# Kernel optimization log

Hardware: AMD Instinct MI355X
Metric: run time of the kernel (lower is better)

Reference implementation:

```python
import math
import jax, jax.numpy as jnp
from jax import lax
import numpy as np

D_MODEL = 1024
BATCH = 32
SEQ = 256
DEPTH = 4
DEC_BATCH = 2
DEC_SEQ = 4096
PAST_LEN = 512

GRID_W = 64
EPS = 1e-6
Q_BLOCK = 128
ROPE_BASE = 10000.0

CHUNK = 128
SG_WIDTH = 512
SG_GROUPS = 8
SG_GROUP_DIM = SG_WIDTH // SG_GROUPS
DIFF_HEADS = 4
DIFF_HEAD_DIM = 64
DIFF_WIDTH = DIFF_HEADS * 2 * DIFF_HEAD_DIM
NA_HEADS = 8
NA_HEAD_DIM = 64
NA_WIDTH = NA_HEADS * NA_HEAD_DIM
NA_WIN_R = 8
NA_WIN_C = 16
FNET_GROUPS = 4
FNET_WIDTH = D_MODEL
FNET_GROUP_DIM = FNET_WIDTH // FNET_GROUPS

N_BRANCH = 4
IN_SIZES = (SG_WIDTH, SG_WIDTH, SG_WIDTH,
            DIFF_WIDTH, DIFF_WIDTH, DIFF_WIDTH, DIFF_WIDTH,
            NA_WIDTH, NA_WIDTH, NA_WIDTH, NA_WIDTH,
            FNET_WIDTH, N_BRANCH * D_MODEL)
IN_WIDTH = sum(IN_SIZES)
IN_SPLITS = tuple(int(v) for v in np.cumsum(IN_SIZES)[:-1])


def rms_norm(x, g):
    xf = x.astype(jnp.float32)
    y = xf * lax.rsqrt(jnp.mean(xf * xf, axis=-1, keepdims=True) + EPS)
    return (y * g.astype(jnp.float32)).astype(x.dtype)


def axial_rope(x, n_tokens):
    dh = x.shape[-1]
    half = dh // 2
    nf = half // 2
    t = jnp.arange(n_tokens)
    row = (t // GRID_W).astype(jnp.float32)
    col = (t % GRID_W).astype(jnp.float32)
    inv = ROPE_BASE ** (-jnp.arange(nf, dtype=jnp.float32) / nf)

    def rot(xp, pos):
        ang = pos[:, None] * inv[None, :]
        cos = jnp.cos(ang)[None, :, None, None, :]
        sin = jnp.sin(ang)[None, :, None, None, :]
        x1, x2 = xp[..., :nf], xp[..., nf:]
        return jnp.concatenate([x1 * cos - x2 * sin, x2 * cos + x1 * sin], axis=-1)

    xf = x.astype(jnp.float32)
    return jnp.concatenate([rot(xf[..., :half], row), rot(xf[..., half:], col)], axis=-1).astype(x.dtype)


def _query_blocks(q):
    b, sq = q.shape[:2]
    return jnp.moveaxis(q.reshape((b, sq // Q_BLOCK, Q_BLOCK) + q.shape[2:]), 1, 0)


def _merge_blocks(o):
    o = jnp.moveaxis(o, 0, 1)
    return o.reshape((o.shape[0], o.shape[1] * o.shape[2]) + o.shape[3:])


def diff_attention(q, k, v, lam):
    scale = DIFF_HEAD_DIM ** -0.5

    def block(qb):
        s = jnp.einsum('bqhmd,bkhmd->bhmqk', qb, k, preferred_element_type=jnp.float32) * scale
        p = jax.nn.softmax(s, axis=-1)
        a = p[:, :, 0] - lam * p[:, :, 1]
        return jnp.einsum('bhqk,bkhe->bqhe', a.astype(v.dtype), v)

    return _merge_blocks(lax.map(block, _query_blocks(q)))


def context_attention(q, k, v):
    scale = q.shape[-1] ** -0.5

    def block(qb):
        s = jnp.einsum('bqhd,bkhd->bhqk', qb, k, preferred_element_type=jnp.float32) * scale
        p = jax.nn.softmax(s, axis=-1).astype(v.dtype)
        return jnp.einsum('bhqk,bkhd->bqhd', p, v)

    return _merge_blocks(lax.map(block, _query_blocks(q)))


def neighbourhood_attention(q, k, v, ck, cv, rpb):
    b, s, h, dh = q.shape
    rows = s // GRID_W
    kr = min(NA_WIN_R, rows)
    scale = dh ** -0.5
    r = jnp.arange(rows)
    r0 = jnp.clip(r - kr // 2, 0, rows - kr)
    row_idx = r0[:, None] + jnp.arange(kr)[None, :]
    c = jnp.arange(GRID_W)
    c0 = jnp.clip(c - NA_WIN_C // 2, 0, GRID_W - NA_WIN_C)
    in_win = (c[None, :] >= c0[:, None]) & (c[None, :] < c0[:, None] + NA_WIN_C)

    qg = q.reshape(b, rows, GRID_W, h, dh)
    kg = k.reshape(b, rows, GRID_W, h, dh)[:, row_idx]
    vg = v.reshape(b, rows, GRID_W, h, dh)[:, row_idx]

    s_loc = jnp.einsum('brqhd,brjkhd->brhqjk', qg, kg, preferred_element_type=jnp.float32) * scale
    dr = row_idx - r[:, None]
    dc = jnp.clip(c[None, :] - c[:, None], -(NA_WIN_C - 1), NA_WIN_C - 1)
    bias = rpb[:, dr[:, :, None, None] + NA_WIN_R - 1, dc[None, None] + NA_WIN_C - 1]
    bias = jnp.transpose(bias, (1, 0, 3, 2, 4)).astype(jnp.float32)
    s_loc = jnp.where(in_win[None, None, None, :, None, :], s_loc + bias[None], -jnp.inf)
    s_loc = s_loc.reshape(b, rows, h, GRID_W, kr * GRID_W)

    s_ctx = jnp.einsum('brqhd,bkhd->brhqk', qg, ck, preferred_element_type=jnp.float32) * scale
    p = jax.nn.softmax(jnp.concatenate([s_loc, s_ctx], axis=-1), axis=-1).astype(v.dtype)
    p_loc = p[..., :kr * GRID_W].reshape(b, rows, h, GRID_W, kr, GRID_W)
    p_ctx = p[..., kr * GRID_W:]
    out = (jnp.einsum('brhqjk,brjkhd->brqhd', p_loc, vg)
           + jnp.einsum('brhqk,bkhd->brqhd', p_ctx, cv))
    return out.reshape(b, s, h, dh)


def spatial_gating(u, v, g_v, w_s, b_s):
    b, l, _ = v.shape
    vn = rms_norm(v, g_v).reshape(b, l // CHUNK, CHUNK, SG_GROUPS, SG_GROUP_DIM)
    s = jnp.einsum('gpq,bnqgc->bnpgc', w_s, vn) + b_s.T[None, None, :, :, None]
    return u * s.reshape(b, l, SG_WIDTH)


def fourier_mix(h):
    b, l, _ = h.shape
    hg = h.astype(jnp.float32).reshape(b, l, FNET_GROUPS, FNET_GROUP_DIM)
    f = jnp.fft.fft2(hg, axes=(1, 3), norm='ortho').real
    return f.reshape(b, l, FNET_WIDTH).astype(h.dtype)


def trunk_layer(x, cond, l, lp, ctx):
    (w_mod, b_mod, g_pre, g_post, w_in, sg_norm_g, sg_w, sg_b, lq1, lk1, lq2, lk2, subln_g, rpb,
     p_sg, p_diff, p_na, p_fnet, w_o) = lp
    b, s, _ = x.shape
    shift, scale, gate = jnp.split(jax.nn.silu(cond) @ w_mod + b_mod, 3, axis=-1)
    h = rms_norm(x, g_pre) * (1 + scale) + shift
    (sg_u, sg_v, sg_gate, dq, dk, dv, d_gate, nq, nk, nv, n_gate, f_gate, merge) = jnp.split(
        h @ w_in, IN_SPLITS, axis=-1)

    y_sg = spatial_gating(sg_u, sg_v, sg_norm_g, sg_w, sg_b)

    dq = dq.reshape(b, s, DIFF_HEADS, 2, DIFF_HEAD_DIM)
    dk = dk.reshape(b, s, DIFF_HEADS, 2, DIFF_HEAD_DIM)
    dv = dv.reshape(b, s, DIFF_HEADS, 2 * DIFF_HEAD_DIM)
    nq = nq.reshape(b, s, NA_HEADS, NA_HEAD_DIM)
    nk = nk.reshape(b, s, NA_HEADS, NA_HEAD_DIM)
    nv = nv.reshape(b, s, NA_HEADS, NA_HEAD_DIM)
    lam_init = 0.8 - 0.6 * math.exp(-0.3 * l)
    lam = (jnp.exp(jnp.sum(lq1.astype(jnp.float32) * lk1.astype(jnp.float32)))
           - jnp.exp(jnp.sum(lq2.astype(jnp.float32) * lk2.astype(jnp.float32))) + lam_init)

    if ctx is None:
        new_ctx = (dk.reshape(b, s, DIFF_HEADS, 2 * DIFF_HEAD_DIM), dv, nk, nv)
        y_diff = diff_attention(dq, dk, dv, lam)
        y_na = context_attention(nq, nk, nv)
    else:
        ck_d, cv_d, ck_n, cv_n = ctx
        n_ctx = ck_d.shape[1]
        dq = axial_rope(dq, s)
        dk = axial_rope(dk, s)
        k_all = jnp.concatenate([dk, ck_d.reshape(b, n_ctx, DIFF_HEADS, 2, DIFF_HEAD_DIM)], axis=1)
        v_all = jnp.concatenate([dv, cv_d], axis=1)
        y_diff = diff_attention(dq, k_all, v_all, lam)
        y_na = neighbourhood_attention(nq, nk, nv, ck_n, cv_n, rpb)
        new_ctx = None

    y_diff = (rms_norm(y_diff, subln_g) * (1 - lam_init)).reshape(b, s, DIFF_WIDTH)
    y_na = y_na.reshape(b, s, NA_WIDTH)
    y_f = fourier_mix(h)

    g = jax.nn.sigmoid(merge.reshape(b, s, N_BRANCH, D_MODEL))
    mixed = (g[..., 0, :] * ((y_sg * jax.nn.silu(sg_gate)) @ p_sg)
             + g[..., 1, :] * ((y_diff * jax.nn.silu(d_gate)) @ p_diff)
             + g[..., 2, :] * ((y_na * jax.nn.silu(n_gate)) @ p_na)
             + g[..., 3, :] * ((y_f * jax.nn.silu(f_gate)) @ p_fnet))
    out = rms_norm(mixed @ w_o, g_post)
    return x + gate * out, new_ctx


def setup_inputs(seed: int = 0) -> dict:
    key = jax.random.key(seed)
    ks = jax.random.split(key, 32)
    D = D_MODEL

    def nrm(k, shape, s):
        return jax.random.normal(k, shape, jnp.float32) * s

    return {
        "x_prompt": nrm(ks[0], (BATCH, SEQ, D), 1.0),
        "x_sample": nrm(ks[1], (DEC_BATCH, DEC_SEQ, D), 1.0),
        "cache_diff_k": nrm(ks[2], (DEC_BATCH, DEPTH, PAST_LEN, DIFF_HEADS, 2 * DIFF_HEAD_DIM), 1.0),
        "cache_diff_v": nrm(ks[3], (DEC_BATCH, DEPTH, PAST_LEN, DIFF_HEADS, 2 * DIFF_HEAD_DIM), 1.0),
        "cache_na_k": nrm(ks[4], (DEC_BATCH, DEPTH, PAST_LEN, NA_HEADS, NA_HEAD_DIM), 1.0),
        "cache_na_v": nrm(ks[5], (DEC_BATCH, DEPTH, PAST_LEN, NA_HEADS, NA_HEAD_DIM), 1.0),
        "c": nrm(ks[6], (DEC_BATCH, D), 1.0),
        "c_ctx": nrm(ks[7], (D,), 1.0),
        "w_mod": nrm(ks[8], (DEPTH, D, 3 * D), 0.5 * D ** -0.5),
        "b_mod": nrm(ks[9], (DEPTH, 3 * D), 0.02),
        "g_pre": 1.0 + nrm(ks[10], (DEPTH, D), 0.02),
        "g_post": 1.0 + nrm(ks[11], (DEPTH, D), 0.02),
        "w_in": nrm(ks[12], (DEPTH, D, IN_WIDTH), D ** -0.5),
        "sg_norm_g": 1.0 + nrm(ks[13], (DEPTH, SG_WIDTH), 0.02),
        "sg_w": nrm(ks[14], (DEPTH, SG_GROUPS, CHUNK, CHUNK), CHUNK ** -0.5),
        "sg_b": 1.0 + nrm(ks[15], (DEPTH, SG_GROUPS, CHUNK), 0.1),
        "diff_lam_q1": nrm(ks[16], (DEPTH, DIFF_HEAD_DIM), 0.1),
        "diff_lam_k1": nrm(ks[17], (DEPTH, DIFF_HEAD_DIM), 0.1),
        "diff_lam_q2": nrm(ks[18], (DEPTH, DIFF_HEAD_DIM), 0.1),
        "diff_lam_k2": nrm(ks[19], (DEPTH, DIFF_HEAD_DIM), 0.1),
        "diff_subln_g": 1.0 + nrm(ks[20], (DEPTH, 2 * DIFF_HEAD_DIM), 0.02),
        "na_rpb": nrm(ks[21], (DEPTH, NA_HEADS, 2 * NA_WIN_R - 1, 2 * NA_WIN_C - 1), 0.02),
        "w_proj_sg": nrm(ks[22], (DEPTH, SG_WIDTH, D), SG_WIDTH ** -0.5),
        "w_proj_diff": nrm(ks[23], (DEPTH, DIFF_WIDTH, D), DIFF_WIDTH ** -0.5),
        "w_proj_na": nrm(ks[24], (DEPTH, NA_WIDTH, D), NA_WIDTH ** -0.5),
        "w_proj_fnet": nrm(ks[25], (DEPTH, FNET_WIDTH, D), FNET_WIDTH ** -0.5),
        "w_out": nrm(ks[26], (DEPTH, D, D), D ** -0.5),
    }


def reference(x_prompt, x_sample, cache_diff_k, cache_diff_v, cache_na_k, cache_na_v, c, c_ctx,
              w_mod, b_mod, g_pre, g_post, w_in, sg_norm_g, sg_w, sg_b,
              diff_lam_q1, diff_lam_k1, diff_lam_q2, diff_lam_k2, diff_subln_g, na_rpb,
              w_proj_sg, w_proj_diff, w_proj_na, w_proj_fnet, w_out):
    y_p = x_prompt
    y_s = x_sample
    cond_s = c[:, None, :]
    dk_list, dv_list, nk_list, nv_list = [], [], [], []
    for l in range(DEPTH):
        lp = (w_mod[l], b_mod[l], g_pre[l], g_post[l], w_in[l], sg_norm_g[l], sg_w[l], sg_b[l],
              diff_lam_q1[l], diff_lam_k1[l], diff_lam_q2[l], diff_lam_k2[l], diff_subln_g[l], na_rpb[l],
              w_proj_sg[l], w_proj_diff[l], w_proj_na[l], w_proj_fnet[l], w_out[l])
        y_p, (ndk, ndv, nnk, nnv) = trunk_layer(y_p, c_ctx, l, lp, None)
        dk_list.append(ndk)
        dv_list.append(ndv)
        nk_list.append(nnk)
        nv_list.append(nnv)
        y_s, _ = trunk_layer(y_s, cond_s, l, lp,
# ... rest of the reference not shown
```

## Files before the change

### kernel.hip

```cpp
#include <hip/hip_runtime.h>
#include <hip/hip_cooperative_groups.h>
#include <cstdio>
#include <cstdint>
namespace cg = cooperative_groups;

#define LAS __attribute__((address_space(3)))
typedef unsigned short bf16_t;
typedef short bf16x8 __attribute__((ext_vector_type(8)));
typedef short s16x4 __attribute__((ext_vector_type(4)));
typedef float f32x4 __attribute__((ext_vector_type(4)));
typedef float f32x16 __attribute__((ext_vector_type(16)));
typedef unsigned u32x4 __attribute__((ext_vector_type(4)));
typedef unsigned u32x2 __attribute__((ext_vector_type(2)));

constexpr int DM = 1024, TOK = 16384, TCTX = 8192, NIN = 10752, LDACT = 9216, LDY = 2560;
constexpr int A_SGU = 0, A_SGG = 512, A_DQ = 1024, A_DK = 1536, A_DG = 2048, A_NQ = 2560, A_NK = 3072, A_NG = 3584, A_FG = 4096, A_MG = 5120;
constexpr int Y_SG = 0, Y_D = 512, Y_NA = 1024, Y_F = 1536;
constexpr float EPSN = 1e-6f;
constexpr float QSCALE = 0.125f * 1.4426950408889634f;
constexpr float LOG2E = 1.4426950408889634f;
constexpr int NTHR = 512;
constexpr int LDS_BYTES = 155648;

constexpr size_t MiB = 1u << 20;
constexpr size_t WS_WIN = 0;
constexpr size_t WS_WP = 21 * MiB;
constexpr size_t WS_WO = 26 * MiB;
constexpr size_t WS_CSL = 28 * MiB;
constexpr size_t WS_CDK = 92 * MiB, WS_CDVT = 96 * MiB, WS_CNK = 100 * MiB, WS_CNVT = 104 * MiB;
constexpr size_t WS_SMALL = 108 * MiB;
constexpr size_t WS_CS256 = WS_SMALL, WS_CSP256 = WS_SMALL + 256 * 1024, WS_ROPE = WS_SMALL + 512 * 1024, WS_RPB = WS_SMALL + 576 * 1024,
                 WS_MOD = WS_SMALL + 704 * 1024, WS_SGW = WS_SMALL + 1 * MiB;
constexpr size_t WS_ACT = 112 * MiB;
constexpr size_t WS_R1 = 400 * MiB;
constexpr size_t WS_R2 = 464 * MiB;
constexpr size_t WS_R3 = 528 * MiB;
constexpr size_t WS_YCAT = 576 * MiB;
constexpr size_t WS_END = 656 * MiB;

struct Params {
    const float* in[27];
    float* out;
    unsigned char* ws;
};
typedef const __attribute__((address_space(4))) Params* KP;
enum { I_XP = 0, I_XS, I_CDK, I_CDV, I_CNK, I_CNV, I_C, I_CCTX, I_WMOD, I_BMOD, I_GPRE, I_GPOST, I_WIN, I_SGNG, I_SGW, I_SGB,
       I_LQ1, I_LK1, I_LQ2, I_LK2, I_SUBLN, I_RPB, I_PSG, I_PDIFF, I_PNA, I_PFNET, I_WOUT };

__device__ __forceinline__ unsigned f2bf(float f) { unsigned u = __builtin_bit_cast(unsigned, f); return (u + 0x7fffu + ((u >> 16) & 1u)) >> 16; }
typedef float f32x2_t __attribute__((ext_vector_type(2))); typedef __bf16 bf16x2_t __attribute__((ext_vector_type(2)));
__device__ __forceinline__ unsigned pk2(float lo, float hi) { f32x2_t v = {lo, hi}; bf16x2_t b = __builtin_convertvector(v, bf16x2_t); return __builtin_bit_cast(unsigned, b); }
__device__ __forceinline__ float bf2f(unsigned short b) { return __builtin_bit_cast(float, (unsigned)b << 16); }
__device__ __forceinline__ float bflo(unsigned w) { return __builtin_bit_cast(float, w << 16); }
__device__ __forceinline__ float bfhi(unsigned w) { return __builtin_bit_cast(float, w & 0xffff0000u); }
__device__ __forceinline__ float wave_sum(float v) {
#pragma unroll
    for (int o = 1; o < 64; o <<= 1) v += __shfl_xor(v, o);
    return v;
}
constexpr float LOG2E_ = 1.4426950408889634f;
__device__ __forceinline__ float fexp2(float x) { return __builtin_amdgcn_exp2f(x); }
__device__ __forceinline__ float sigmoidf_(float x) { return __builtin_amdgcn_rcpf(1.0f + __builtin_amdgcn_exp2f(-LOG2E_ * x)); }
__device__ __forceinline__ float einvsig_(float x) { return 1.0f + __builtin_amdgcn_exp2f(-LOG2E_ * x); }
__device__ __forceinline__ float siluf_(float x) { return x * __builtin_amdgcn_rcpf(1.0f + __builtin_amdgcn_exp2f(-LOG2E_ * x)); }
__device__ __forceinline__ int ltid() { int t = threadIdx.x; asm volatile("" : "+v"(t)); return t; }
#if defined(__HIP_DEVICE_COMPILE__)
__device__ __forceinline__ KP kparams() { KP p = (KP)__builtin_amdgcn_kernarg_segment_ptr(); asm volatile("" : "+s"(p)); return p; }
#endif
#if defined(__HIP_DEVICE_COMPILE__)
#define KPARAMS const KP PP = kparams(); const Params P = *PP
#else
#define KPARAMS const Params P{}
#endif
__device__ __forceinline__ unsigned char* lws(const Params& P) { unsigned char* w = P.ws; asm volatile("" : "+s"(w)); return w; }
__device__ __forceinline__ int lbid() { int b = blockIdx.x; asm volatile("" : "+s"(b)); return b; }
__device__ __forceinline__ int crow(int r, int hi) { return (r & 3) + 8 * (r >> 2) + 4 * hi; }

namespace pg8 {
constexpr int BM = 256, BK = 64, HALF = 128, HTB = HALF * BK * 2, STAGE_BYTES = 8 * HTB;
__device__ __forceinline__ int lds_byte(int r, int c) { const int st = (r >> 4) * 2 + (c >> 5), rr = r & 15, cc = c & 31, ob = rr * 64 + cc * 2; return st * 1024 + (ob ^ (((ob >> 9) & 1) << 5)); }
__device__ __forceinline__ int perm32(int rho) { const int n = rho >> 4, i = rho & 15; return 8 * (i >> 2) + 4 * n + (i & 3); }
__device__ __forceinline__ void stage_rc(int b, int& R, int& C) { const int st = b / 1024, sb = b % 1024, swz = sb ^ (((sb >> 9) & 1) << 5); R = (st >> 1) * 16 + swz / 64; C = (st & 1) * 32 + (swz % 64) / 2; }
struct Unit { int pm, pn, x; };

template <class Job, class Epi>
__device__ __forceinline__ void gemm_phase(LAS unsigned char* lds, const Job& J, const Epi& E) {
    const int tid = ltid(), wid = __builtin_amdgcn_readfirstlane(tid >> 6), lane = tid & 63, wr = wid >> 2, wc = wid & 3, fr = lane & 15, fq = lane >> 4;
    const int K = J.K, nt = K / BK;
    unsigned voffA[2], voffB[2];
#pragma unroll
    for (int i = 0; i < 2; ++i) { int R, C; stage_rc(tid * 16 + i * 8192, R, C);
        const int Rb = (R & ~31) + perm32(R & 31);
        voffA[i] = (unsigned)(R * J.lda + C) * 2u; voffB[i] = (unsigned)(Rb * J.ldb + C) * 2u; }
    const size_t kstep = (size_t)(BK * 2);
    const size_t hstepA = (size_t)HALF * J.lda * 2, hstepB = (size_t)HALF * J.ldb * 2;
    const unsigned ldsw = (unsigned)wid * 1024u;
    const int aoff = lds_byte(wr * 64 + fr, fq * 8), boff = lds_byte(wc * 32 + fr, fq * 8);
#define PG8_SA(b, h) (((b) * 2 + (h)) * HTB)
#define PG8_SB(b, h) ((4 + (b) * 2 + (h)) * HTB)
#define PG8_STAGE(bufoff, gbase, voff) do { _Pragma("unroll") for (int _i = 0; _i < 2; ++_i) \
        __builtin_amdgcn_global_load_lds((const unsigned*)((const char*)(gbase) + (voff)[_i]), (LAS unsigned*)(lds + (bufoff) + ldsw + _i * 8192), 16, 0, 0); } while (0)
#define PG8_LDA(dst, b, h) do { _Pragma("unroll") for (int m = 0; m < 4; ++m) _Pragma("unroll") for (int k = 0; k < 2; ++k) dst[m][k] = *(const LAS bf16x8*)(lds + PG8_SA(b, h) + aoff + m * 2048 + k * 1024); } while (0)
#define PG8_LDB(dst, b, h) do { _Pragma("unroll") for (int n = 0; n < 2; ++n) _Pragma("unroll") for (int k = 0; k < 2; ++k) dst[n][k] = *(const LAS bf16x8*)(lds + PG8_SB(b, h) + boff + n * 2048 + k * 1024); } while (0)
#define PG8_MMA(ai, bj, At, Bt) do { __builtin_amdgcn_s_setprio(1); _Pragma("unroll") for (int m = 0; m < 4; ++m) _Pragma("unroll") for (int n = 0; n < 2; ++n) _Pragma("unroll") for (int k = 0; k < 2; ++k) \
        acc[ai][bj][m][n] = __builtin_amdgcn_mfma_f32_16x16x32_bf16(Bt[n][k], At[m][k], acc[ai][bj][m][n], 0, 0, 0); __builtin_amdgcn_s_setprio(0); } while (0)
#define PG8_WAIT_V(n) asm volatile("s_waitcnt vmcnt(" #n ")" ::: "memory")
#define PG8_WAIT_L(n) asm volatile("s_waitcnt lgkmcnt(" #n ")" ::: "memory")
#define PG8_BAR __builtin_amdgcn_s_barrier()
// ... 7 lines not shown
        for (int b = 0; b < 2; ++b)
#pragma unroll
            for (int m = 0; m < 4; ++m)
#pragma unroll
                for (int n = 0; n < 2; ++n) acc[a][b][m][n] = (f32x4){0.f, 0.f, 0.f, 0.f};
    bf16x8 At[4][2], B0[2][2], B1[2][2];
    const char* cA; const char* cB;
    J.ptrs(cur, cA, cB);
    PG8_STAGE(PG8_SB(0, 0), cB, voffB); PG8_STAGE(PG8_SB(0, 1), cB + hstepB, voffB); PG8_STAGE(PG8_SA(0, 0), cA, voffA); PG8_STAGE(PG8_SA(0, 1), cA + hstepA, voffA);
    if (wr == 1) PG8_BAR;
    PG8_WAIT_V(2); PG8_BAR;
    PG8_STAGE(PG8_SB(1, 0), cB + kstep, voffB); PG8_STAGE(PG8_SA(1, 0), cA + kstep, voffA); PG8_STAGE(PG8_SB(1, 1), cB + hstepB + kstep, voffB);
    PG8_WAIT_V(6); PG8_BAR;
    for (;;) {
        const bool has_next = J.next(ui + 1, nxt);
        const char* nA = cA; const char* nB = cB;
        if (has_next) J.ptrs(nxt, nA, nB);
        for (int t = 0; t < nt; t += 2) {
            if constexpr (Epi::HOOK) { if (E.want(t)) E.hook(acc, cur, t, wr, wc, fr, fq); }
            const bool last = (t == nt - 2);
            const char* a1 = cA + (size_t)(t + 1) * kstep;
            const char* a2 = last ? nA : cA + (size_t)(t + 2) * kstep; const char* b2 = last ? nB : cB + (size_t)(t + 2) * kstep;
            const char* a3 = a2 + kstep; const char* b3 = b2 + kstep;
            PG8_LDB(B0, 0, 0); PG8_LDB(B1, 0, 1); PG8_SCHED; PG8_LDA(At, 0, 0); PG8_STAGE(PG8_SA(1, 1), a1 + hstepA, voffA);
            PG8_WAIT_V(8); PG8_WAIT_L(0); PG8_BAR; PG8_MMA(0, 0, At, B0); PG8_MMA(0, 1, At, B1); PG8_BAR; PG8_SCHED;
            PG8_LDA(At, 0, 1); PG8_STAGE(PG8_SB(0, 0), b2, voffB); PG8_STAGE(PG8_SB(0, 1), b2 + hstepB, voffB); PG8_STAGE(PG8_SA(0, 0), a2, voffA);
            PG8_WAIT_V(8); PG8_WAIT_L(0); PG8_BAR; PG8_MMA(1, 0, At, B0); PG8_MMA(1, 1, At, B1); PG8_BAR; PG8_SCHED;
            PG8_LDB(B0, 1, 0); PG8_LDB(B1, 1, 1); PG8_SCHED; PG8_LDA(At, 1, 0); PG8_STAGE(PG8_SA(0, 1), a2 + hstepA, voffA);
            PG8_WAIT_V(8); PG8_WAIT_L(0); PG8_BAR; PG8_MMA(0, 0, At, B0); PG8_MMA(0, 1, At, B1); PG8_BAR; PG8_SCHED;
            PG8_LDA(At, 1, 1); PG8_STAGE(PG8_SB(1, 0), b3, voffB); PG8_STAGE(PG8_SB(1, 1), b3 + hstepB, voffB); PG8_STAGE(PG8_SA(1, 0), a3, voffA);
            PG8_WAIT_V(8); PG8_WAIT_L(0); PG8_BAR; PG8_MMA(1, 0, At, B0); PG8_MMA(1, 1, At, B1); PG8_BAR; PG8_SCHED;
        }
        if (wr == 0) PG8_BAR;
        E(acc, cur, wr, wc, fr, fq);
        if (!has_next) break;
#pragma unroll
        for (int a = 0; a < 2; ++a)
#pragma unroll
            for (int b = 0; b < 2; ++b)
#pragma unroll
                for (int m = 0; m < 4; ++m)
#pragma unroll
                    for (int n = 0; n < 2; ++n) acc[a][b][m][n] = (f32x4){0.f, 0.f, 0.f, 0.f};
        cur = nxt; cA = nA; cB = nB; ++ui;
        if (wr == 1) PG8_BAR;
    }
    PG8_WAIT_V(0);
    PG8_BAR;
#undef PG8_SA
#undef PG8_SB
#undef PG8_STAGE
#undef PG8_LDA
#undef PG8_LDB
#undef PG8_MMA
#undef PG8_WAIT_V
#undef PG8_WAIT_L
#undef PG8_BAR
#undef PG8_SCHED
}
}
using pg8::Unit;

struct Job {
    const bf16_t* A; const bf16_t* B; int lda, ldb, K;
    int nM, nN, nX, G, c;
    long sAm, sAn, sAx, sBm, sBn, sBx;
    int order;
    __device__ __forceinline__ bool next(int i, Unit& u) const {
        const int L = i * G + c; const int per = nM * nN;
        if (L >= per * nX) return false;
        const int x = L / per; int r = L - x * per;
        u.x = x;
        if (order == 1) {
            { const int q = per / 8, rr = per % 8, xcd = r % 8, off = r / 8; r = (xcd < rr ? xcd * (q + 1) : rr * (q + 1) + (xcd - rr) * q) + off; }
            const int nig = 8 * nN, gid = r / nig, fm = gid * 8, gsz = (nM - fm) < 8 ? (nM - fm) : 8;
            u.pm = fm + ((r % nig) % gsz); u.pn = (r % nig) / gsz;
        } else { u.pm = r % nM; u.pn = r / nM; }
        return true;
    }
    __device__ __forceinline__ void ptrs(const Unit& u, const char*& a, const char*& b) const {
        a = (const char*)(A + (long)u.pm * sAm + (long)u.pn * sAn + (long)u.x * sAx);
        b = (const char*)(B + (long)u.pm * sBm + (long)u.pn * sBn + (long)u.x * sBx);
    }
};

#define EPI_ARGS const f32x4 (&acc)[2][2][4][2], const Unit& u, int wr, int wc, int fr, int fq

struct EpiIn {
    static constexpr bool HOOK = false;
    bf16_t* ACT; float* out_dk; float* out_nk; const float* rope; int layer;
    __device__ __forceinline__ void operator()(EPI_ARGS) const {
        const int seg = u.pn >> 1; const bool lat = u.pm >= 32;
        int mode = 0;
        if (seg == 8 || seg == 9) mode = 1;
        else if (seg >= 10) mode = 2;
        else if (seg == 2 || seg == 5) mode = 3;
        const bool dorope = lat && (seg == 2 || seg == 3);
        float* fo = nullptr;
        if (!lat && seg == 3) fo = out_dk; else if (!lat && seg == 6) fo = out_nk;
        const int cq = wc * 32 + 8 * fq;
#pragma unroll
        for (int ai = 0; ai < 2; ++ai)
#pragma unroll
            for (int m = 0; m < 4; ++m) {
                const int rt = ai * 128 + wr * 64 + m * 16 + fr;
                const size_t row = (size_t)u.pm * 256 + rt;
                bf16_t* arow = ACT + row * LDACT + (size_t)u.pn * 256 + cq;
                f32x4 cs0 = {1.f, 1.f, 1.f, 1.f}, cs1 = cs0, sn0 = {0.f, 0.f, 0.f, 0.f}, sn1 = sn0;
                if (dorope) { const int t = (int)(row - TCTX) & 4095; const int pos = (wc & 1) ? (t & 63) : (t >> 6);
                    const float* rp = rope + pos * 32 + 8 * (fq & 1); const float sg = (fq < 2) ? -1.0f : 1.0f;
                    cs0 = *(const f32x4*)rp; cs1 = *(const f32x4*)(rp + 4); sn0 = *(const f32x4*)(rp + 16) * sg; sn1 = *(const f32x4*)(rp + 20) * sg; }
#pragma unroll
                for (int bj = 0; bj < 2; ++bj) {
                    f32x4 v0 = acc[ai][bj][m][0], v1 = acc[ai][bj][m][1];
                    if (fo) {
                        float* fp = fo + ((size_t)(u.pm * 4 + layer) * 256 + rt) * 512 + (u.pn & 1) * 256 + bj * 128 + cq;
                        *(f32x4*)fp = v0; *(f32x4*)(fp + 4) = v1;
                    }
                    if (dorope) {
                        f32x4 p0, p1;
#pragma unroll
                        for (int j = 0; j < 4; ++j) { p0[j] = __shfl_xor(v0[j], 32); p1[j] = __shfl_xor(v1[j], 32); }
                        v0 = v0 * cs0 + p0 * sn0; v1 = v1 * cs1 + p1 * sn1;
                    }
                    if (mode == 1) {
#pragma unroll
                        for (int j = 0; j < 4; ++j) { v0[j] = siluf_(v0[j]); v1[j] = siluf_(v1[j]); }
                    } else if (mode == 2) {
#pragma unroll
                        for (int j = 0; j < 4; ++j) { v0[j] = einvsig_(v0[j]); v1[j] = einvsig_(v1[j]); }
                    } else if (mode == 3) { v0 = v0 * QSCALE; v1 = v1 * QSCALE; }
                    u32x4 w; w.x = pk2(v0[0], v0[1]); w.y = pk2(v0[2], v0[3]); w.z = pk2(v1[0], v1[1]); w.w = pk2(v1[2], v1[3]);
                    *(u32x4*)(arow + bj * 128) = w;
                }
            }
    }
};
struct EpiInT {
    static constexpr bool HOOK = false;
    bf16_t* XT; float* out_dv; float* out_nv; int layer;
    __device__ __forceinline__ void operator()(EPI_ARGS) const {
        float* fo = nullptr;
        if (u.pn < 32 && u.pm >= 2) fo = (u.pm < 4) ? out_dv : out_nv;
        const int cq = wc * 32 + 8 * fq;
#pragma unroll
        for (int ai = 0; ai < 2; ++ai)
#pragma unroll
            for (int m = 0; m < 4; ++m) {
                const int rt = ai * 128 + wr * 64 + m * 16 + fr;
                const int feat = u.pm * 256 + rt;
                bf16_t* xrow = XT + (size_t)feat * TOK + (size_t)u.pn * 256 + cq;
#pragma unroll
                for (int bj = 0; bj < 2; ++bj) {
                    const f32x4 v0 = acc[ai][bj][m][0], v1 = acc[ai][bj][m][1];
                    u32x4 w; w.x = pk2(v0[0], v0[1]); w.y = pk2(v0[2], v0[3]); w.z = pk2(v1[0], v1[1]); w.w = pk2(v1[2], v1[3]);
                    *(u32x4*)(xrow + bj * 128) = w;
                    if (fo) { const int s0 = bj * 128 + cq; const int f512 = feat & 511;
                        float* fp = fo + ((size_t)(u.pn * 4 + layer) * 256 + s0) * 512 + f512;
                        fp[0] = v0[0]; fp[512] = v0[1]; fp[1024] = v0[2]; fp[1536] = v0[3];
                        fp[2048] = v1[0]; fp[2560] = v1[1]; fp[3072] = v1[2]; fp[3584] = v1[3]; }
                }
            }
    }
};
struct EpiCdft {
    static constexpr bool HOOK = false;
    bf16_t* YTC; bf16_t* YTL;
    __device__ __forceinline__ void operator()(EPI_ARGS) const {
        const int g = u.pm >> 1, part = u.pm & 1;
        bf16_t* base; size_t ld;
        if (u.pn < 32) { base = YTC + ((size_t)u.pn * 1024 + g * 256) * 512 + part * 256; ld = 512; }
        else { const int q = u.pn - 32; base = YTL + ((size_t)(q >> 4) * 1024 + g * 256) * 8192 + part * 4096 + (q & 15) * 256; ld = 8192; }
#pragma unroll
        for (int ai = 0; ai < 2; ++ai)
#pragma unroll
            for (int m = 0; m < 4; ++m) {
                const int rt = ai * 128 + wr * 64 + m * 16 + fr;
                bf16_t* yrow = base + (size_t)rt * ld + wc * 32 + 8 * fq;
#pragma unroll
                for (int bj = 0; bj < 2; ++bj) { const f32x4 v0 = acc[ai][bj][m][0], v1 = acc[ai][bj][m][1];
                    u32x4 w; w.x = pk2(v0[0], v0[1]); w.y = pk2(v0[2], v0[3]); w.z = pk2(v1[0], v1[1]); w.w = pk2(v1[2], v1[3]);
                    *(u32x4*)(yrow + bj * 128) = w; }
            }
    }
};
struct EpiPdftCtx {
    static constexpr bool HOOK = false;
    const bf16_t* ACT; bf16_t* YCAT; int tokbase, xstride;
    __device__ __forceinline__ void operator()(EPI_ARGS) const {
        const unsigned r0 = (unsigned)tokbase + (unsigned)u.x * xstride + (unsigned)u.pm * 256 + wr * 64 + fr;
        const unsigned c0 = u.pn * 256 + wc * 32 + 8 * fq;
#pragma unroll
        for (int ai = 0; ai < 2; ++ai) {
            u32x4 gt[4][2];
#pragma unroll
            for (int m = 0; m < 4; ++m)
#pragma unroll
                for (int bj = 0; bj < 2; ++bj) gt[m][bj] = *(const u32x4*)(ACT + (size_t)(r0 + ai * 128 + m * 16) * LDACT + A_FG + c0 + bj * 128);
#pragma unroll
            for (int m = 0; m < 4; ++m)
#pragma unroll
                for (int bj = 0; bj < 2; ++bj) { const f32x4 v0 = acc[ai][bj][m][0], v1 = acc[ai][bj][m][1]; const u32x4 g = gt[m][bj];
                    u32x4 w; w.x = pk2(v0[0] * bflo(g.x), v0[1] * bfhi(g.x)); w.y = pk2(v0[2] * bflo(g.y), v0[3] * bfhi(g.y));
                    w.z = pk2(v1[0] * bflo(g.z), v1[1] * bfhi(g.z)); w.w = pk2(v1[2] * bflo(g.w), v1[3] * bfhi(g.w));
                    *(u32x4*)(YCAT + (size_t)(r0 + ai * 128 + m * 16) * LDY + Y_F + c0 + bj * 128) = w; }
        }
    }
};
struct EpiPdftLat {
    static constexpr bool HOOK = false;
    float* PF;
    __device__ __forceinline__ void operator()(EPI_ARGS) const {
        const int part = u.x >> 1, b = u.x & 1;
#pragma unroll
        for (int ai = 0; ai < 2; ++ai)
#pragma unroll
            for (int m = 0; m < 4; ++m) {
                const int rt = ai * 128 + wr * 64 + m * 16 + fr;
                float* prow = PF + ((size_t)part * 8192 + (size_t)b * 4096 + (size_t)u.pm * 256 + rt) * 1024 + u.pn * 256 + wc * 32 + 8 * fq;
#pragma unroll
                for (int bj = 0; bj < 2; ++bj) { *(f32x4*)(prow + bj * 128) = acc[ai][bj][m][0]; *(f32x4*)(prow + bj * 128 + 4) = acc[ai][bj][m][1]; }
            }
    }
};
struct EpiMix {
    static constexpr bool HOOK = true;
    const bf16_t* ACT; bf16_t* MIXB;
    __device__ __forceinline__ bool want(int t) const { return t == 8 || t == 16 || t == 24; }
    __device__ __forceinline__ void hook(f32x4 (&acc)[2][2][4][2], const Unit& u, int t, int wr, int wc, int fr, int fq) const {
        const int b = (t >> 3) - 1;
        unsigned r0 = (unsigned)u.pm * 256 + wr * 64 + fr, cq = wc * 32 + 8 * fq;
        asm volatile("" : "+v"(r0), "+v"(cq));
        const bf16_t* gp = ACT + A_MG + b * 1024 + u.pn * 256 + cq;
        u32x4 ga[2][2][2], gb[2][2][2];
#define MIX_LD(buf, ai, mp) do { _Pragma("unroll") for (int mm = 0; mm < 2; ++mm) _Pragma("unroll") for (int bj = 0; bj < 2; ++bj) { \
            const bf16_t* p = gp + (size_t)(r0 + (ai) * 128 + ((mp) * 2 + mm) * 16) * LDACT + bj * 128; ga[buf][mm][bj] = *(const u32x4*)p; gb[buf][mm][bj] = *(const u32x4*)(p + 1024); } } while (0)
#define MIX_AP(buf, ai, mp) do { _Pragma("unroll") for (int mm = 0; mm < 2; ++mm) _Pragma("unroll") for (int bj = 0; bj < 2; ++bj) { \
            const u32x4 a = ga[buf][mm][bj], d = gb[buf][mm][bj]; f32x4& v0 = acc[ai][bj][(mp) * 2 + mm][0]; f32x4& v1 = acc[ai][bj][(mp) * 2 + mm][1]; \
            v0[0] *= bflo(d.x) * __builtin_amdgcn_rcpf(bflo(a.x)); v0[1] *= bfhi(d.x) * __builtin_amdgcn_rcpf(bfhi(a.x)); \
            v0[2] *= bflo(d.y) * __builtin_amdgcn_rcpf(bflo(a.y)); v0[3] *= bfhi(d.y) * __builtin_amdgcn_rcpf(bfhi(a.y)); \
            v1[0] *= bflo(d.z) * __builtin_amdgcn_rcpf(bflo(a.z)); v1[1] *= bfhi(d.z) * __builtin_amdgcn_rcpf(bfhi(a.z)); \
            v1[2] *= bflo(d.w) * __builtin_amdgcn_rcpf(bflo(a.w)); v1[3] *= bfhi(d.w) * __builtin_amdgcn_rcpf(bfhi(a.w)); } } while (0)
        MIX_LD(0, 0, 0); MIX_LD(1, 0, 1);
        MIX_AP(0, 0, 0); asm volatile("" ::: "memory"); MIX_LD(0, 1, 0);
        MIX_AP(1, 0, 1); asm volatile("" ::: "memory"); MIX_LD(1, 1, 1);
        MIX_AP(0, 1, 0); MIX_AP(1, 1, 1);
        asm volatile("" ::: "memory");
#undef MIX_LD
#undef MIX_AP
    }
    __device__ __forceinline__ void operator()(EPI_ARGS) const {
        const unsigned r0 = (unsigned)u.pm * 256 + wr * 64 + fr;
        const unsigned c0 = u.pn * 256 + wc * 32 + 8 * fq;
        const bf16_t* gp = ACT + A_MG + 3 * 1024 + c0;
#pragma unroll
        for (int ai = 0; ai < 2; ++ai) {
            u32x4 ga[4][2];
#pragma unroll
            for (int m = 0; m < 4; ++m)
#pragma unroll
                for (int bj = 0; bj < 2; ++bj) ga[m][bj] = *(const u32x4*)(gp + (size_t)(r0 + ai * 128 + m * 16) * LDACT + bj * 128);
#pragma unroll
            for (int m = 0; m < 4; ++m)
#pragma unroll
                for (int bj = 0; bj < 2; ++bj) { const f32x4 v0 = acc[ai][bj][m][0], v1 = acc[ai][bj][m][1]; const u32x4 a = ga[m][bj];
#define RC_(x) __builtin_amdgcn_rcpf(x)
                    u32x4 w; w.x = pk2(v0[0] * RC_(bflo(a.x)), v0[1] * RC_(bfhi(a.x))); w.y = pk2(v0[2] * RC_(bflo(a.y)), v0[3] * RC_(bfhi(a.y)));
                    w.z = pk2(v1[0] * RC_(bflo(a.z)), v1[1] * RC_(bfhi(a.z))); w.w = pk2(v1[2] * RC_(bflo(a.w)), v1[3] * RC_(bfhi(a.w)));
#undef RC_
                    *(u32x4*)(MIXB + (size_t)(r0 + ai * 128 + m * 16) * 1024 + c0 + bj * 128) = w; }
        }
    }
};
struct EpiOut {
    static constexpr bool HOOK = false;
    bf16_t* O;
    __device__ __forceinline__ void operator()(EPI_ARGS) const {
#pragma unroll
        for (int ai = 0; ai < 2; ++ai)
#pragma unroll
            for (int m = 0; m < 4; ++m) {
                const int rt = ai * 128 + wr * 64 + m * 16 + fr;
                bf16_t* orow = O + ((size_t)u.pm * 256 + rt) * 1024 + u.pn * 256 + wc * 32 + 8 * fq;
#pragma unroll
                for (int bj = 0; bj < 2; ++bj) { const f32x4 v0 = acc[ai][bj][m][0], v1 = acc[ai][bj][m][1];
                    u32x4 w; w.x = pk2(v0[0], v0[1]); w.y = pk2(v0[2], v0[3]); w.z = pk2(v1[0], v1[1]); w.w = pk2(v1[2], v1[3]);
                    *(u32x4*)(orow + bj * 128) = w; }
            }
    }
};

struct KVSrc { const bf16_t* k0; int ldk0; const bf16_t* v0; int ldv0; int n0; const bf16_t* k1; int ldk1; const bf16_t* v1; int ldv1; };

#define MFMA32(a, b, c) __builtin_amdgcn_mfma_f32_32x32x16_bf16((a), (b), (c), 0, 0, 0)
// ... 455 lines not shown

#ifndef REP_P2
#define REP_P2 1
#endif
#ifndef REP_DFT
#define REP_DFT 1
#endif
#ifndef REP_DL
#define REP_DL 1
#endif
#ifndef REP_AR
#define REP_AR 1
#endif
#ifndef REP_P4
#define REP_P4 1
#endif
#ifndef REP_P5
#define REP_P5 1
#endif
#ifndef REP_CONV
#define REP_CONV 1
#endif

struct EpiC { static constexpr bool HOOK = false; EpiCdft e; __device__ __forceinline__ void operator()(EPI_ARGS) const { Unit v = u; v.pm = u.x * 2 + u.pm; e(acc, v, wr, wc, fr, fq); } };
__device__ __forceinline__ void phase2(int l, LAS unsigned char* lds) {
    KPARAMS;
    unsigned char* ws = lws(P); const int G = gridDim.x, bid = lbid();
    bf16_t* WIN = (bf16_t*)(ws + WS_WIN); bf16_t* HB = (bf16_t*)(ws + WS_R1); bf16_t* ACT = (bf16_t*)(ws + WS_ACT); bf16_t* XT = (bf16_t*)(ws + WS_R3);
#pragma unroll 1
    for (int step = 0; step < 3; ++step) {
        const int which = (bid >= (G >> 1)) ? (step == 0 ? 2 : step - 1) : step;
        if (which == 0) {
            Job J{HB, WIN, 1024, 1024, 1024, 64, 36, 1, G, bid, 256L * 1024, 0, 0, 0, 256L * 1024, 0, 1};
            EpiIn E{ACT, P.out + (size_t)1 * 16777216, P.out + (size_t)3 * 16777216, (const float*)(ws + WS_ROPE), l};
            pg8::gemm_phase(lds, J, E);
        } else if (which == 1) {
            Job J{WIN + (size_t)9216 * 1024, HB, 1024, 1024, 1024, 6, 64, 1, G, bid, 256L * 1024, 0, 0, 0, 256L * 1024, 0, 0};
            EpiInT E{XT, P.out + (size_t)2 * 16777216, P.out + (size_t)4 * 16777216, l};
            pg8::gemm_phase(lds, J, E);
        } else {
            const int hG = G >> 1;
            if (bid >= hG) {
            Job J{(const bf16_t*)(ws + WS_CS256), HB, 256, 1024, 256, 2, 64, 4, hG, bid - hG, 256L * 256, 0, 0, 0, 256L * 1024, 256, 0};
            EpiC E{{(bf16_t*)(ws + WS_R2), (bf16_t*)(ws + WS_R2 + 32 * MiB)}};
            pg8::gemm_phase(lds, J, E);
            }
        }
    }
}

__device__ __forceinline__ void phase3_dft(int l, LAS unsigned char* lds) {
    KPARAMS;
    unsigned char* ws = lws(P); const int G = gridDim.x, bid = lbid(), hG = G >> 1;
    if (bid < hG) {
        Job J{(const bf16_t*)(ws + WS_CSL), (const bf16_t*)(ws + WS_R2 + 32 * MiB), 8192, 8192, 8192, 16, 4, 2, hG, bid, 256L * 8192, 0, 0, 0, 256L * 8192, 1024L * 8192, 0};
        EpiPdftCtx E{(const bf16_t*)(ws + WS_ACT), (bf16_t*)(ws + WS_YCAT), TCTX, 4096};
        pg8::gemm_phase(lds, J, E);
    } else {
        Job J{(const bf16_t*)(ws + WS_CSP256), (const bf16_t*)(ws + WS_R2), 512, 512, 512, 1, 4, 32, G - hG, bid - hG, 0, 0, 0, 0, 256L * 512, 1024L * 512, 0};
        EpiPdftCtx E{(const bf16_t*)(ws + WS_ACT), (bf16_t*)(ws + WS_YCAT), 0, 256};
        pg8::gemm_phase(lds, J, E);
    }
}

__device__ __forceinline__ void na_unit(int l, int id, LAS unsigned char* lds) {
    KPARAMS;
    unsigned char* ws = lws(P);
    const bf16_t* ACT = (const bf16_t*)(ws + WS_ACT); const bf16_t* XT = (const bf16_t*)(ws + WS_R3); bf16_t* YCAT = (bf16_t*)(ws + WS_YCAT);
    const int tid = ltid(), wid = __builtin_amdgcn_readfirstlane(tid >> 6), lane = tid & 63, r32 = lane & 31, hi = lane >> 5;
        const int xc = id & 7, jj = id >> 3, b = xc >> 2, hg = (xc >> 1) & 1, r = (xc & 1) * 32 + jj;
        const int r0 = min(max(r - 4, 0), 56);
        const size_t base = TCTX + (size_t)b * 4096;
        KVSrc S{ACT + (base + (size_t)r0 * 64) * LDACT + A_NK + hg * 256, LDACT, XT + (size_t)(1024 + hg * 256) * TOK + base + (size_t)r0 * 64, TOK, 8,
                (const bf16_t*)(ws + WS_CNK) + ((size_t)(b * 4 + l) * 512) * 512 + hg * 256, 512, (const bf16_t*)(ws + WS_CNVT) + ((size_t)(b * 4 + l) * 512 + hg * 256) * 512, 512};
        const int hl = wid >> 1, qh = wid & 1, h = hg * 4 + hl, qc = qh * 32 + r32;
        const size_t tok = base + (size_t)r * 64 + qc;
        f32x16 o[2]; float lsum;
        LAS float* rpbl = (LAS float*)(lds + 141312);
        { const float* rsrc = (const float*)(ws + WS_RPB) + (size_t)(l * 8 + hg * 4) * 15 * 31;
          for (int i = tid; i < 4 * 15 * 31; i += NTHR) rpbl[i] = rsrc[i]; }
        attn_core<64, 256, 2>(lds, ACT + tok * LDACT + A_NQ + h * 64, S, 16, hl * 64, hl * 64, rpbl + hl * 15 * 31, r0 - r, qc, o, lsum);
        attn_store64(o, lsum, ACT + tok * LDACT + A_NG + h * 64, YCAT + tok * LDY + Y_NA + h * 64, hi);
}

__device__ __forceinline__ void phase3_attn_a(int l, LAS unsigned char* lds) {
    KPARAMS;
    unsigned char* ws = lws(P); const int G = gridDim.x, bid = lbid();
    const bf16_t* ACT = (const bf16_t*)(ws + WS_ACT); const bf16_t* XT = (const bf16_t*)(ws + WS_R3); bf16_t* YCAT = (bf16_t*)(ws + WS_YCAT);
    const int tid = ltid(), wid = __builtin_amdgcn_readfirstlane(tid >> 6), lane = tid & 63, r32 = lane & 31, hi = lane >> 5;
    const float lam_init = 0.8f - 0.6f * expf(-0.3f * (float)l);
    const float d1 = wave_sum(P.in[I_LQ1][l * 64 + lane] * P.in[I_LK1][l * 64 + lane]);
    const float d2 = wave_sum(P.in[I_LQ2][l * 64 + lane] * P.in[I_LK2][l * 64 + lane]);
    const float lam = expf(d1) - expf(d2) + lam_init;
// ... 19 lines not shown
        attn_core<64, 64, 0>(lds, ACT + tok * LDACT + A_NQ + h * 64, S, 4, 0, 0, nullptr, 0, 0, o, lsum);
        attn_store64(o, lsum, ACT + tok * LDACT + A_NG + h * 64, YCAT + tok * LDY + Y_NA + h * 64, hi);
    }
    for (int id = G - 1 - bid; id < 128; id += G)
        spatial_unit(lds, id, ACT, XT, (const bf16_t*)(ws + WS_SGW) + (size_t)l * 8 * 128 * 128, P.in[I_SGB] + l * 1024, P.in[I_SGNG] + l * 512, YCAT);
    }
}

__device__ __forceinline__ void phase3_attn_b(int l, LAS unsigned char* lds) {
    KPARAMS;
    unsigned char* ws = lws(P); const int G = gridDim.x, bid = lbid();
    const bf16_t* ACT = (const bf16_t*)(ws + WS_ACT); const bf16_t* XT = (const bf16_t*)(ws + WS_R3); bf16_t* YCAT = (bf16_t*)(ws + WS_YCAT);
    const int tid = ltid(), wid = __builtin_amdgcn_readfirstlane(tid >> 6), lane = tid & 63, r32 = lane & 31, hi = lane >> 5;
    const float lam_init = 0.8f - 0.6f * expf(-0.3f * (float)l);
    const float d1 = wave_sum(P.in[I_LQ1][l * 64 + lane] * P.in[I_LK1][l * 64 + lane]);
    const float d2 = wave_sum(P.in[I_LQ2][l * 64 + lane] * P.in[I_LK2][l * 64 + lane]);
    const float lam = expf(d1) - expf(d2) + lam_init;
    const float* subln = P.in[I_SUBLN] + l * 128;
#pragma unroll 1
    for (int rp = 0; rp < REP_DL; ++rp)
    for (int id = bid; id < 256; id += G) {
        const int bh = id & 7, qb = id >> 3, b = bh >> 2, h = bh & 3;
        const size_t base = TCTX + (size_t)b * 4096;
        KVSrc S{ACT + base * LDACT + A_DK + h * 128, LDACT, XT + (size_t)(512 + h * 128) * TOK + base, TOK, 64,
                (const bf16_t*)(ws + WS_CDK) + ((size_t)(b * 4 + l) * 512) * 512 + h * 128, 512, (const bf16_t*)(ws + WS_CDVT) + ((size_t)(b * 4 + l) * 512 + h * 128) * 512, 512};
        diff_unit(lds, ACT, YCAT, S, 72, base + (size_t)qb * 128, h, lam, lam_init, subln);
    }
}

__device__ __forceinline__ void phase_mix(LAS unsigned char* lds) {
    KPARAMS;
    unsigned char* ws = lws(P); const int G = gridDim.x, bid = lbid();
    Job J{(const bf16_t*)(ws + WS_YCAT), (const bf16_t*)(ws + WS_WP), LDY, LDY, LDY, 64, 4, 1, G, bid, 256L * LDY, 0, 0, 0, 256L * LDY, 0, 1};
    EpiMix E{(const bf16_t*)(ws + WS_ACT), (bf16_t*)(ws + WS_R3)};
    pg8::gemm_phase(lds, J, E);
}

__device__ __forceinline__ void phase5(LAS unsigned char* lds) {
    KPARAMS;
    unsigned char* ws = lws(P); const int G = gridDim.x, bid = lbid();
    Job J{(const bf16_t*)(ws + WS_R3), (const bf16_t*)(ws + WS_WO), 1024, 1024, 1024, 64, 4, 1, G, bid, 256L * 1024, 0, 0, 0, 256L * 1024, 0, 1};
    EpiOut E{(bf16_t*)(ws + WS_ACT)};
    pg8::gemm_phase(lds, J, E);
}

__global__ void __launch_bounds__(NTHR, 2) fwd_megakernel(Params P) {
    extern __shared__ __attribute__((aligned(16))) unsigned char smem[];
    LAS unsigned char* lds = (LAS unsigned char*)smem;
    cg::grid_group grid = cg::this_grid();
    if (threadIdx.x < 16) ((LAS unsigned*)(lds + LDS_BARST))[threadIdx.x] = 0u;
    if (blockIdx.x == 0) { unsigned* bar = (unsigned*)(P.ws + WS_BAR); for (int i = threadIdx.x; i < XCD_BAR_WORDS; i += NTHR) __hip_atomic_store(bar + i, 0u, __ATOMIC_RELAXED, __HIP_MEMORY_SCOPE_AGENT); }
    prologue(lds);
    grid.sync();
    if (threadIdx.x == 0) (void)xb_add((unsigned*)(P.ws + WS_BAR) + XB_XCNT(xb_xcc_id()), 1u);
#pragma unroll 1
    for (int l = 0; l < 4; ++l) {
#pragma unroll 1
        for (int rp = 0; rp < REP_CONV; ++rp) convert_layer_weights(l, lds);
        p1_rows(l);
        gbar(lds);
#pragma unroll 1
        for (int rp = 0; rp < REP_P2; ++rp) phase2(l, lds);
        gbar(lds);
#pragma unroll 1
        for (int rp = 0; rp < REP_DFT; ++rp) phase3_dft(l, lds);
        phase3_attn_a(l, lds);
        phase3_attn_b(l, lds);
// ... 36 lines not shown
```

Before: 4.350 ms.

## Store gate activations in fragment-tiled layout to coalesce epilogue reads and writes

The input-projection epilogue now writes the Fourier and mix gate columns (segments 8 and up) into a separate buffer tiled by 256x256 output tile, in the exact per-lane MFMA fragment order. The Pdft, Mix hook and Out epilogues read those tiles back with contiguous per-lane offsets instead of strided rows of the wide activation matrix, and the activation row stride shrinks accordingly. This aims to turn scattered 16-byte accesses across long rows into coalesced streams and to cut the activation footprint. The cost is a more rigid layout coupling between producer and consumer epilogues and a new workspace region.

```diff
diff --git a/kernel.hip b/kernel.hip
--- a/kernel.hip
+++ b/kernel.hip
@@ -13,7 +13,8 @@
 typedef unsigned u32x4 __attribute__((ext_vector_type(4)));
 typedef unsigned u32x2 __attribute__((ext_vector_type(2)));
 
-constexpr int DM = 1024, TOK = 16384, TCTX = 8192, NIN = 10752, LDACT = 9216, LDY = 2560;
+constexpr int DM = 1024, TOK = 16384, TCTX = 8192, NIN = 10752, LDACT = 4160, LDY = 2560;
+constexpr int GF_TILES = 20, GF_TILE = 65536;
 constexpr int A_SGU = 0, A_SGG = 512, A_DQ = 1024, A_DK = 1536, A_DG = 2048, A_NQ = 2560, A_NK = 3072, A_NG = 3584, A_FG = 4096, A_MG = 5120;
 constexpr int Y_SG = 0, Y_D = 512, Y_NA = 1024, Y_F = 1536;
 constexpr float EPSN = 1e-6f;
@@ -32,7 +33,8 @@
 constexpr size_t WS_CS256 = WS_SMALL, WS_CSP256 = WS_SMALL + 256 * 1024, WS_ROPE = WS_SMALL + 512 * 1024, WS_RPB = WS_SMALL + 576 * 1024,
                  WS_MOD = WS_SMALL + 704 * 1024, WS_SGW = WS_SMALL + 1 * MiB;
 constexpr size_t WS_ACT = 112 * MiB;
-constexpr size_t WS_R1 = 400 * MiB;
+constexpr size_t WS_GF = WS_ACT + 132 * MiB;
+constexpr size_t WS_R1 = 432 * MiB;
 constexpr size_t WS_R2 = 464 * MiB;
 constexpr size_t WS_R3 = 528 * MiB;
 constexpr size_t WS_YCAT = 576 * MiB;
@@ -74,6 +76,7 @@
 #endif
 __device__ __forceinline__ unsigned char* lws(const Params& P) { unsigned char* w = P.ws; asm volatile("" : "+s"(w)); return w; }
 __device__ __forceinline__ int lbid() { int b = blockIdx.x; asm volatile("" : "+s"(b)); return b; }
+__device__ __forceinline__ unsigned gf_off(int wr, int wc, int ai, int m, int bj, int lane) { return (((((unsigned)(wr * 4 + wc) * 2 + ai) * 4 + m) * 2 + bj) * 64 + lane) * 8u; }
 __device__ __forceinline__ int crow(int r, int hi) { return (r & 3) + 8 * (r >> 2) + 4 * hi; }
 
 namespace pg8 {
@@ -147,7 +150,8 @@
             PG8_WAIT_V(8); PG8_WAIT_L(0); PG8_BAR; PG8_MMA(1, 0, At, B0); PG8_MMA(1, 1, At, B1); PG8_BAR; PG8_SCHED;
         }
         if (wr == 0) PG8_BAR;
-        E(acc, cur, wr, wc, fr, fq);
+        { int fr_ = fr, fq_ = fq; asm volatile("" : "+v"(fr_), "+v"(fq_));
+          E(acc, cur, wr, wc, fr_, fq_); }
         if (!has_next) break;
 #pragma unroll
         for (int a = 0; a < 2; ++a)
@@ -203,9 +207,12 @@
 
 struct EpiIn {
     static constexpr bool HOOK = false;
-    bf16_t* ACT; float* out_dk; float* out_nk; const float* rope; int layer;
+    bf16_t* ACT; float* out_dk; float* out_nk; const float* rope; int layer; bf16_t* GF;
     __device__ __forceinline__ void operator()(EPI_ARGS) const {
         const int seg = u.pn >> 1; const bool lat = u.pm >= 32;
+        int pm_ = u.pm, pn_ = u.pn; asm volatile("" : "+s"(pm_), "+s"(pn_));
+        bf16_t* gft = (seg >= 8) ? GF + (size_t)(pm_ * GF_TILES + (pn_ - 16)) * GF_TILE : nullptr;
+        const int bstride = (seg >= 8) ? 512 : 128;
         int mode = 0;
         if (seg == 8 || seg == 9) mode = 1;
         else if (seg >= 10) mode = 2;
@@ -220,7 +227,7 @@
             for (int m = 0; m < 4; ++m) {
                 const int rt = ai * 128 + wr * 64 + m * 16 + fr;
                 const size_t row = (size_t)u.pm * 256 + rt;
-                bf16_t* arow = ACT + row * LDACT + (size_t)u.pn * 256 + cq;
+                bf16_t* arow = gft ? gft + gf_off(wr, wc, ai, m, 0, fr + 16 * fq) : ACT + row * LDACT + (size_t)u.pn * 256 + cq;
                 f32x4 cs0 = {1.f, 1.f, 1.f, 1.f}, cs1 = cs0, sn0 = {0.f, 0.f, 0.f, 0.f}, sn1 = sn0;
                 if (dorope) { const int t = (int)(row - TCTX) & 4095; const int pos = (wc & 1) ? (t & 63) : (t >> 6);
                     const float* rp = rope + pos * 32 + 8 * (fq & 1); const float sg = (fq < 2) ? -1.0f : 1.0f;
@@ -246,7 +253,7 @@
                         for (int j = 0; j < 4; ++j) { v0[j] = einvsig_(v0[j]); v1[j] = einvsig_(v1[j]); }
                     } else if (mode == 3) { v0 = v0 * QSCALE; v1 = v1 * QSCALE; }
                     u32x4 w; w.x = pk2(v0[0], v0[1]); w.y = pk2(v0[2], v0[3]); w.z = pk2(v1[0], v1[1]); w.w = pk2(v1[2], v1[3]);
-                    *(u32x4*)(arow + bj * 128) = w;
+                    *(u32x4*)(arow + bj * bstride) = w;
                 }
             }
     }
@@ -305,13 +312,14 @@
     __device__ __forceinline__ void operator()(EPI_ARGS) const {
         const unsigned r0 = (unsigned)tokbase + (unsigned)u.x * xstride + (unsigned)u.pm * 256 + wr * 64 + fr;
         const unsigned c0 = u.pn * 256 + wc * 32 + 8 * fq;
+        const bf16_t* gft = ACT + (size_t)(((tokbase + u.x * xstride) >> 8) + u.pm) * GF_TILES * GF_TILE + (size_t)u.pn * GF_TILE;
 #pragma unroll
         for (int ai = 0; ai < 2; ++ai) {
             u32x4 gt[4][2];
 #pragma unroll
             for (int m = 0; m < 4; ++m)
 #pragma unroll
-                for (int bj = 0; bj < 2; ++bj) gt[m][bj] = *(const u32x4*)(ACT + (size_t)(r0 + ai * 128 + m * 16) * LDACT + A_FG + c0 + bj * 128);
+                for (int bj = 0; bj < 2; ++bj) gt[m][bj] = *(const u32x4*)(gft + gf_off(wr, wc, ai, m, bj, fr + 16 * fq));
 #pragma unroll
             for (int m = 0; m < 4; ++m)
 #pragma unroll
@@ -344,12 +352,13 @@
     __device__ __forceinline__ bool want(int t) const { return t == 8 || t == 16 || t == 24; }
     __device__ __forceinline__ void hook(f32x4 (&acc)[2][2][4][2], const Unit& u, int t, int wr, int wc, int fr, int fq) const {
         const int b = (t >> 3) - 1;
-        unsigned r0 = (unsigned)u.pm * 256 + wr * 64 + fr, cq = wc * 32 + 8 * fq;
-        asm volatile("" : "+v"(r0), "+v"(cq));
-        const bf16_t* gp = ACT + A_MG + b * 1024 + u.pn * 256 + cq;
+        unsigned r0 = (unsigned)u.pm * 256 + wr * 64 + fr, cq = wc * 32 + 8 * fq; int lane_ = fr + 16 * fq;
+        asm volatile("" : "+v"(r0), "+v"(cq), "+v"(lane_));
+        const bf16_t* gp = ACT + (size_t)(u.pm * GF_TILES + 4 + b * 4 + u.pn) * GF_TILE;
+        (void)r0; (void)cq;
         u32x4 ga[2][2][2], gb[2][2][2];
 #define MIX_LD(buf, ai, mp) do { _Pragma("unroll") for (int mm = 0; mm < 2; ++mm) _Pragma("unroll") for (int bj = 0; bj < 2; ++bj) { \
-            const bf16_t* p = gp + (size_t)(r0 + (ai) * 128 + ((mp) * 2 + mm) * 16) * LDACT + bj * 128; ga[buf][mm][bj] = *(const u32x4*)p; gb[buf][mm][bj] = *(const u32x4*)(p + 1024); } } while (0)
+            const bf16_t* p = gp + gf_off(wr, wc, ai, (mp) * 2 + mm, bj, lane_); ga[buf][mm][bj] = *(const u32x4*)p; gb[buf][mm][bj] = *(const u32x4*)(p + 4 * GF_TILE); } } while (0)
 #define MIX_AP(buf, ai, mp) do { _Pragma("unroll") for (int mm = 0; mm < 2; ++mm) _Pragma("unroll") for (int bj = 0; bj < 2; ++bj) { \
             const u32x4 a = ga[buf][mm][bj], d = gb[buf][mm][bj]; f32x4& v0 = acc[ai][bj][(mp) * 2 + mm][0]; f32x4& v1 = acc[ai][bj][(mp) * 2 + mm][1]; \
             v0[0] *= bflo(d.x) * __builtin_amdgcn_rcpf(bflo(a.x)); v0[1] *= bfhi(d.x) * __builtin_amdgcn_rcpf(bfhi(a.x)); \
@@ -367,14 +376,14 @@
     __device__ __forceinline__ void operator()(EPI_ARGS) const {
         const unsigned r0 = (unsigned)u.pm * 256 + wr * 64 + fr;
         const unsigned c0 = u.pn * 256 + wc * 32 + 8 * fq;
-        const bf16_t* gp = ACT + A_MG + 3 * 1024 + c0;
+        const bf16_t* gp = ACT + (size_t)(u.pm * GF_TILES + 4 + 12 + u.pn) * GF_TILE;
 #pragma unroll
         for (int ai = 0; ai < 2; ++ai) {
             u32x4 ga[4][2];
 #pragma unroll
             for (int m = 0; m < 4; ++m)
 #pragma unroll
-                for (int bj = 0; bj < 2; ++bj) ga[m][bj] = *(const u32x4*)(gp + (size_t)(r0 + ai * 128 + m * 16) * LDACT + bj * 128);
+                for (int bj = 0; bj < 2; ++bj) ga[m][bj] = *(const u32x4*)(gp + gf_off(wr, wc, ai, m, bj, fr + 16 * fq));
 #pragma unroll
             for (int m = 0; m < 4; ++m)
 #pragma unroll
@@ -896,7 +905,7 @@
         const int which = (bid >= (G >> 1)) ? (step == 0 ? 2 : step - 1) : step;
         if (which == 0) {
             Job J{HB, WIN, 1024, 1024, 1024, 64, 36, 1, G, bid, 256L * 1024, 0, 0, 0, 256L * 1024, 0, 1};
-            EpiIn E{ACT, P.out + (size_t)1 * 16777216, P.out + (size_t)3 * 16777216, (const float*)(ws + WS_ROPE), l};
+            EpiIn E{ACT, P.out + (size_t)1 * 16777216, P.out + (size_t)3 * 16777216, (const float*)(ws + WS_ROPE), l, (bf16_t*)(ws + WS_GF)};
             pg8::gemm_phase(lds, J, E);
         } else if (which == 1) {
             Job J{WIN + (size_t)9216 * 1024, HB, 1024, 1024, 1024, 6, 64, 1, G, bid, 256L * 1024, 0, 0, 0, 256L * 1024, 0, 0};
@@ -918,11 +927,11 @@
     unsigned char* ws = lws(P); const int G = gridDim.x, bid = lbid(), hG = G >> 1;
     if (bid < hG) {
         Job J{(const bf16_t*)(ws + WS_CSL), (const bf16_t*)(ws + WS_R2 + 32 * MiB), 8192, 8192, 8192, 16, 4, 2, hG, bid, 256L * 8192, 0, 0, 0, 256L * 8192, 1024L * 8192, 0};
-        EpiPdftCtx E{(const bf16_t*)(ws + WS_ACT), (bf16_t*)(ws + WS_YCAT), TCTX, 4096};
+        EpiPdftCtx E{(const bf16_t*)(ws + WS_GF), (bf16_t*)(ws + WS_YCAT), TCTX, 4096};
         pg8::gemm_phase(lds, J, E);
     } else {
         Job J{(const bf16_t*)(ws + WS_CSP256), (const bf16_t*)(ws + WS_R2), 512, 512, 512, 1, 4, 32, G - hG, bid - hG, 0, 0, 0, 0, 256L * 512, 1024L * 512, 0};
-        EpiPdftCtx E{(const bf16_t*)(ws + WS_ACT), (bf16_t*)(ws + WS_YCAT), 0, 256};
+        EpiPdftCtx E{(const bf16_t*)(ws + WS_GF), (bf16_t*)(ws + WS_YCAT), 0, 256};
         pg8::gemm_phase(lds, J, E);
     }
 }
@@ -1008,7 +1017,7 @@
     KPARAMS;
     unsigned char* ws = lws(P); const int G = gridDim.x, bid = lbid();
     Job J{(const bf16_t*)(ws + WS_YCAT), (const bf16_t*)(ws + WS_WP), LDY, LDY, LDY, 64, 4, 1, G, bid, 256L * LDY, 0, 0, 0, 256L * LDY, 0, 1};
-    EpiMix E{(const bf16_t*)(ws + WS_ACT), (bf16_t*)(ws + WS_R3)};
+    EpiMix E{(const bf16_t*)(ws + WS_GF), (bf16_t*)(ws + WS_R3)};
     pg8::gemm_phase(lds, J, E);
 }
 
```

Measured after the change: 4.296 ms. Within noise of the previous version (-1.2%).
